# Kernel optimization log

Measured on AMD Instinct MI355X. Metric: run time of the kernel, lower is better.

Reference implementation:

```python
import jax, jax.numpy as jnp
from jax import lax

D_MODEL = 1024
BATCH = 32
SEQ = 2048
DEPTH = 1
DEC_BATCH = 2
DEC_SEQ = 16384

N_Q_HEADS = 8
N_KV_HEADS = 2
HEAD_DIM = 64
ATTN_WIDTH = N_Q_HEADS * HEAD_DIM
KV_WIDTH = N_KV_HEADS * HEAD_DIM
WINDOW = 128
BLOCK = 128
ROPE_THETA = 10000.0
LRU_WIDTH = 512
LRU_BLOCKS = 8
LRU_BLOCK_DIM = LRU_WIDTH // LRU_BLOCKS
LRU_C = 8.0
CONV_WIDTH = 4
CONV_LEFT = 2
MIX_WIDTH = ATTN_WIDTH + LRU_WIDTH
IN_WIDTH = ATTN_WIDTH + 2 * KV_WIDTH + 2 * LRU_WIDTH
PEER_HEADS = 8
PEER_NKEYS = 128
PEER_EXPERTS = PEER_NKEYS * PEER_NKEYS
PEER_DKEY = 256
PEER_HALF = PEER_DKEY // 2
PEER_TOPK = 16
PEER_CHUNK = 128
PLE_DIM = 256
EPS = 1e-6


def rms_norm(x, g):
    xf = x.astype(jnp.float32)
    y = xf * lax.rsqrt(jnp.mean(xf * xf, axis=-1, keepdims=True) + EPS)
    return (y * g.astype(jnp.float32)).astype(x.dtype)


def apply_rope(t):
    seq = t.shape[1]
    half = HEAD_DIM // 2
    inv_freq = ROPE_THETA ** (-jnp.arange(half, dtype=jnp.float32) / half)
    ang = jnp.arange(seq, dtype=jnp.float32)[:, None] * inv_freq[None, :]
    cos = jnp.cos(ang)[None, :, None, :]
    sin = jnp.sin(ang)[None, :, None, :]
    tf = t.astype(jnp.float32)
    t1, t2 = tf[..., :half], tf[..., half:]
    return jnp.concatenate([t1 * cos - t2 * sin, t2 * cos + t1 * sin], axis=-1).astype(t.dtype)


def banded_window_attention(q, k, v, sink):
    b, s = q.shape[0], q.shape[1]
    nb = s // BLOCK
    grp = N_Q_HEADS // N_KV_HEADS
    qb = q.astype(jnp.float32).reshape(b, nb, BLOCK, N_KV_HEADS, grp, HEAD_DIM)

    def bands(t):
        tp = jnp.pad(t.astype(jnp.float32), ((0, 0), (BLOCK, BLOCK), (0, 0), (0, 0)))
        tp = tp.reshape(b, nb + 2, BLOCK, N_KV_HEADS, HEAD_DIM)
        return jnp.concatenate([tp[:, :-2], tp[:, 1:-1], tp[:, 2:]], axis=2)

    kb = bands(k)
    vb = bands(v)
    scores = jnp.einsum('bnqkgd,bnckd->bnkgqc', qb, kb) * (HEAD_DIM ** -0.5)
    qpos = jnp.arange(nb)[:, None] * BLOCK + jnp.arange(BLOCK)[None, :]
    kpos = (jnp.arange(nb)[:, None] - 1) * BLOCK + jnp.arange(3 * BLOCK)[None, :]
    valid = ((jnp.abs(qpos[:, :, None] - kpos[:, None, :]) <= WINDOW)
             & (kpos[:, None, :] >= 0) & (kpos[:, None, :] < s))
    scores = jnp.where(valid[None, :, None, None], scores, -jnp.inf)
    sink_l = sink.astype(jnp.float32).reshape(N_KV_HEADS, grp)[None, None, :, :, None, None]
    m = jnp.maximum(jnp.max(scores, axis=-1, keepdims=True), sink_l)
    e = jnp.exp(scores - m)
    denom = jnp.sum(e, axis=-1, keepdims=True) + jnp.exp(sink_l - m)
    out = jnp.einsum('bnkgqc,bnckd->bnqkgd', e / denom, vb)
    return out.reshape(b, s, ATTN_WIDTH)


def centred_dwconv(x, w, bias):
    y = lax.conv_general_dilated(
        x, w[:, None, :].astype(x.dtype), window_strides=(1,),
        padding=[(CONV_LEFT, CONV_WIDTH - 1 - CONV_LEFT)],
        dimension_numbers=('NWC', 'WIO', 'NWC'), feature_group_count=LRU_WIDTH)
    return y + bias.astype(x.dtype)


def linear_combine(left, right):
    a_l, h_l = left
    a_r, h_r = right
    return a_l * a_r, a_r * h_l + h_r


def rglru_scan(xc, wa, ba, wx, bx, lam):
    b, s, _ = xc.shape
    xf = xc.astype(jnp.float32)
    xb = xf.reshape(b, s, LRU_BLOCKS, LRU_BLOCK_DIM)
    gate_r = jax.nn.sigmoid(jnp.einsum('bshi,hij->bshj', xb, wa.astype(jnp.float32)).reshape(b, s, LRU_WIDTH)
                            + ba.astype(jnp.float32))
    gate_i = jax.nn.sigmoid(jnp.einsum('bshi,hij->bshj', xb, wx.astype(jnp.float32)).reshape(b, s, LRU_WIDTH)
                            + bx.astype(jnp.float32))
    log_a = LRU_C * gate_r * jax.nn.log_sigmoid(lam.astype(jnp.float32))
    a = jnp.exp(log_a)
    u = jnp.sqrt(-jnp.expm1(2.0 * log_a)) * (gate_i * xf)
    _, h = lax.associative_scan(linear_combine, (a, u), axis=1)
    return h


def peer_ffn(x, wq, keys, u_tab, v_tab):
    b, s, d = x.shape
    xt = x.reshape(-1, PEER_CHUNK, d)

    def retrieve(xc):
        q = (xc @ wq).astype(jnp.float32).reshape(PEER_CHUNK, PEER_HEADS, 2, PEER_HALF)
        sub = jnp.einsum('thpd,hpkd->thpk', q, keys.astype(jnp.float32))
        sub_s, sub_i = lax.top_k(sub, PEER_TOPK)
        cand_s = (sub_s[:, :, 0, :, None] + sub_s[:, :, 1, None, :]).reshape(PEER_CHUNK, PEER_HEADS, -1)
        cand_i = (sub_i[:, :, 0, :, None] * PEER_NKEYS + sub_i[:, :, 1, None, :]).reshape(PEER_CHUNK, PEER_HEADS, -1)
        best_s, pos = lax.top_k(cand_s, PEER_TOPK)
        idx = jnp.take_along_axis(cand_i, pos, axis=-1)
        g = jax.nn.softmax(best_s, axis=-1)
        u_e = jnp.take(u_tab, idx, axis=0).astype(jnp.float32)
        act = jax.nn.gelu(jnp.einsum('td,thkd->thk', xc.astype(jnp.float32), u_e))
        v_e = jnp.take(v_tab, idx, axis=0).astype(jnp.float32)
        return jnp.einsum('thk,thkd->td', g * act, v_e).astype(xc.dtype)

    return lax.map(retrieve, xt).reshape(b, s, d)


def setup_inputs(seed: int = 0) -> dict:
    key = jax.random.key(seed)
    ks = jax.random.split(key, 26)
    nrm = jax.random.normal
    f32 = jnp.float32
    uu = jax.random.uniform(ks[13], (DEPTH, 2, LRU_WIDTH), f32, minval=0.9, maxval=0.999)
    a0 = uu ** (1.0 / LRU_C)
    lru_lambda = jnp.log(a0) - jnp.log1p(-a0)
    return {
        'x_prompt': nrm(ks[0], (BATCH, SEQ, D_MODEL), f32),
        'x_sample': nrm(ks[1], (DEC_BATCH, DEC_SEQ, D_MODEL), f32),
        'p_prompt': nrm(ks[2], (DEPTH, BATCH, SEQ, PLE_DIM), f32),
        'p_sample': nrm(ks[3], (DEPTH, DEC_BATCH, DEC_SEQ, PLE_DIM), f32),
        'mix_norm_g': 1.0 + 0.05 * nrm(ks[4], (DEPTH, D_MODEL), f32),
        'w_in': nrm(ks[5], (DEPTH, D_MODEL, IN_WIDTH), f32) * D_MODEL ** -0.5,
        'attn_sink': 0.5 * nrm(ks[6], (DEPTH, N_Q_HEADS), f32),
        'conv_w': 0.5 * nrm(ks[7], (DEPTH, CONV_WIDTH, LRU_WIDTH), f32),
        'conv_b': 0.01 * nrm(ks[8], (DEPTH, LRU_WIDTH), f32),
        'lru_wa': nrm(ks[9], (DEPTH, 2, LRU_BLOCKS, LRU_BLOCK_DIM, LRU_BLOCK_DIM), f32) * LRU_BLOCK_DIM ** -0.5,
        'lru_ba': 0.01 * nrm(ks[10], (DEPTH, 2, LRU_WIDTH), f32),
        'lru_wx': nrm(ks[11], (DEPTH, 2, LRU_BLOCKS, LRU_BLOCK_DIM, LRU_BLOCK_DIM), f32) * LRU_BLOCK_DIM ** -0.5,
        'lru_bx': 0.01 * nrm(ks[12], (DEPTH, 2, LRU_WIDTH), f32),
        'lru_lambda': lru_lambda,
        'attn_out_norm_g': 1.0 + 0.05 * nrm(ks[14], (DEPTH, ATTN_WIDTH), f32),
        'lru_out_norm_g': 1.0 + 0.05 * nrm(ks[15], (DEPTH, LRU_WIDTH), f32),
        'w_out': nrm(ks[16], (DEPTH, MIX_WIDTH, D_MODEL), f32) * MIX_WIDTH ** -0.5,
        'ffn_norm_g': 1.0 + 0.05 * nrm(ks[17], (DEPTH, D_MODEL), f32),
        'peer_wq': nrm(ks[18], (DEPTH, D_MODEL, PEER_HEADS * PEER_DKEY), f32) * D_MODEL ** -0.5,
        'peer_keys': nrm(ks[19], (DEPTH, PEER_HEADS, 2, PEER_NKEYS, PEER_HALF), f32) * PEER_HALF ** -0.5,
        'peer_u': nrm(ks[20], (DEPTH, PEER_EXPERTS, D_MODEL), f32) * D_MODEL ** -0.5,
        'peer_v': 0.3 * nrm(ks[21], (DEPTH, PEER_EXPERTS, D_MODEL), f32),
        'ple_norm_g': 1.0 + 0.05 * nrm(ks[22], (DEPTH, D_MODEL), f32),
        'ple_w_gate': nrm(ks[23], (DEPTH, D_MODEL, D_MODEL), f32) * D_MODEL ** -0.5,
        'ple_w_proj': nrm(ks[24], (DEPTH, PLE_DIM, D_MODEL), f32) * PLE_DIM ** -0.5,
        'final_norm_g': 1.0 + 0.05 * nrm(ks[25], (D_MODEL,), f32),
    }


def reference(x_prompt, x_sample, p_prompt, p_sample, mix_norm_g, w_in, attn_sink, conv_w, conv_b,
              lru_wa, lru_ba, lru_wx, lru_bx, lru_lambda, attn_out_norm_g, lru_out_norm_g, w_out,
              ffn_norm_g, peer_wq, peer_keys, peer_u, peer_v, ple_norm_g, ple_w_gate, ple_w_proj,
              final_norm_g):
    o1 = ATTN_WIDTH
    o2 = o1 + KV_WIDTH
    o3 = o2 + KV_WIDTH
    o4 = o3 + LRU_WIDTH

    def encoder(x, p):
        h = x
        b, s, _ = x.shape
        for l in range(DEPTH):
            xn = rms_norm(h, mix_norm_g[l])
            z = xn @ w_in[l]
            q, k, v, xr, gr = jnp.split(z, [o1, o2, o3, o4], axis=-1)
            q = apply_rope(q.reshape(b, s, N_Q_HEADS, HEAD_DIM))
            k = apply_rope(k.reshape(b, s, N_KV_HEADS, HEAD_DIM))
            v = v.reshape(b, s, N_KV_HEADS, HEAD_DIM)
            attn = banded_window_attention(q, k, v, attn_sink[l]).astype(h.dtype)
            xc = centred_dwconv(xr, conv_w[l], conv_b[l])
            h_fwd = rglru_scan(xc, lru_wa[l, 0], lru_ba[l, 0], lru_wx[l, 0], lru_bx[l, 0], lru_lambda[l, 0])
            h_bwd = jnp.flip(rglru_scan(jnp.flip(xc, axis=1), lru_wa[l, 1], lru_ba[l, 1], lru_wx[l, 1],
                                        lru_bx[l, 1], lru_lambda[l, 1]), axis=1)
            lru = (jax.nn.gelu(gr.astype(jnp.float32)) * (h_fwd + h_bwd)).astype(h.dtype)
            merged = jnp.concatenate([rms_norm(attn, attn_out_norm_g[l]), rms_norm(lru, lru_out_norm_g[l])], axis=-1)
            h = h + merged @ w_out[l]
            h = h + peer_ffn(rms_norm(h, ffn_norm_g[l]), peer_wq[l], peer_keys[l], peer_u[l], peer_v[l])
            gate = jax.nn.sigmoid(rms_norm(h, ple_norm_g[l]) @ ple_w_gate[l])
            h = h + gate * (p[l] @ ple_w_proj[l])
        return rms_norm(h, final_norm_g)

    y_prompt = encoder(x_prompt, p_prompt)
    y_sample = encoder(x_sample, p_sample)
    return (y_prompt, y_sample)
```

## Files before the change

kernel.hip:

```cpp
#include <hip/hip_runtime.h>
#include <hip/hip_cooperative_groups.h>
#include <cstdio>
#include <cstdint>
namespace cg = cooperative_groups;

typedef unsigned short bf16_t;
typedef __bf16 bf16x8 __attribute__((ext_vector_type(8)));
typedef __bf16 bf16x2v __attribute__((ext_vector_type(2)));
typedef float f32x4 __attribute__((ext_vector_type(4)));
typedef float f32x16 __attribute__((ext_vector_type(16)));
typedef float f32x2 __attribute__((ext_vector_type(2)));

constexpr int NT = 98304;
constexpr int NTP = 65536;
constexpr float EPS = 1e-6f;
constexpr int LDS_BYTES = 147456;
constexpr int NTHREADS = 512;
#define REP_GEMM 1
#define REP_MIX 1
#define REP_PEER 1

constexpr size_t MiB = 1ull << 20;
constexpr size_t OFF_R0 = 0;
constexpr size_t OFF_R1 = 192 * MiB;
// ... 217 lines not shown

__device__ __forceinline__ void phase_prep(const P& p, const int wv) {
    const int gtid = blockIdx.x * NTHREADS + opaque_tid(wv), gstride = gridDim.x * NTHREADS;
    const int lane = gtid & 63, gw = gtid >> 6, nw = gstride >> 6;
    char* ws = p.ws;
    {
        const float* g = p.mix_g;
        prep_wT(p.w_in, (bf16_t*)(ws + OFF_WIN), 1024, 1792, gtid, gstride,
                [](int n) { if (n >= 640) return n; int pp = n & 63; return (n & ~63) + (pp >> 5) * 16 + ((pp >> 4) & 1) * 32 + (pp & 15); },
                [g](int k) { return g[k]; });
    }
    {
        const float *ga = p.attn_g, *gl = p.lru_g;
        prep_wT(p.w_out, (bf16_t*)(ws + OFF_WOUT), 1024, 1024, gtid, gstride, [](int n) { return n; },
                [ga, gl](int k) { return k < 512 ? ga[k] : gl[k - 512]; });
    }
    {
        const float* g = p.ffn_g;
        prep_wT(p.peer_wq, (bf16_t*)(ws + OFF_WQ), 1024, 2048, gtid, gstride, [](int n) { return n; }, [g](int k) { return g[k]; });
    }
    {
        const float* g = p.ple_g;
        prep_wT(p.ple_wg, (bf16_t*)(ws + OFF_WG), 1024, 1024, gtid, gstride, [](int n) { return n; }, [g](int k) { return g[k]; });
    }
    prep_wT(p.ple_wp, (bf16_t*)(ws + OFF_WP), 256, 1024, gtid, gstride, [](int n) { return n; }, [](int) { return 1.f; });
    {
        bf16_t* kb = (bf16_t*)(ws + OFF_KEYS);
        for (int i = gtid; i < 16 * 128 * 128 / 2; i += gstride) {
            float2 v = ((const float2*)p.peer_keys)[i];
            ((unsigned*)kb)[i] = pk2(v.x, v.y);
        }
    }
    {
        bf16_t* lw = (bf16_t*)(ws + OFF_LW);
        for (int i = gtid; i < 2 * 2 * 8 * 64 * 64; i += gstride) {
            const int e = i & 7, ln = (i >> 3) & 63, ks = (i >> 9) & 3, cb = (i >> 11) & 1, h = (i >> 12) & 7, mat = (i >> 15) & 1, dir = (i >> 16) & 1;
            const int tl = ln & 31, hf = ln >> 5;
            const int j = cb * 32 + tl;
            const int ii = 16 * ks + 8 * (e >> 2) + 4 * hf + (e & 3);
            const float* srcw = mat ? p.lru_wx : p.lru_wa;
            const float v = srcw[(((size_t)dir * 8 + h) * 64 + ii) * 64 + j];
            lw[i] = (bf16_t)(pk2(v, 0.f) & 0xffff);
        }
        float* ls = (float*)(ws + OFF_LS);
        for (int i = gtid; i < 1024; i += gstride) {
            const float lam = p.lru_lam[i];
            ls[i] = lam >= 0.f ? -log1pf(expf(-lam)) : lam - log1pf(expf(lam));
        }
    }
    {
        const float* g = p.ffn_g;
        const float4* us = (const float4*)p.peer_u;
        const float4* vs = (const float4*)p.peer_v;
        uint4* ud = (uint4*)(ws + OFF_UT);
        uint4* vd = (uint4*)(ws + OFF_VT);
        for (int i = gtid; i < 16384 * 64; i += gstride) {
            unsigned uo[4], vo[4];
#pragma unroll
            for (int q = 0; q < 4; ++q) {
                const float4 u = us[(size_t)i * 4 + q], v = vs[(size_t)i * 4 + q];
                const float4 gg = ((const float4*)g)[(i * 4 + q) & 255];
                int a = __builtin_amdgcn_cvt_pk_fp8_f32(u.x * gg.x * 64.f, u.y * gg.y * 64.f, 0, false);
                a = __builtin_amdgcn_cvt_pk_fp8_f32(u.z * gg.z * 64.f, u.w * gg.w * 64.f, a, true);
                int b = __builtin_amdgcn_cvt_pk_fp8_f32(v.x * 8.f, v.y * 8.f, 0, false);
                b = __builtin_amdgcn_cvt_pk_fp8_f32(v.z * 8.f, v.w * 8.f, b, true);
                uo[q] = (unsigned)a; vo[q] = (unsigned)b;
            }
            const int e_ = i >> 6, c16 = i & 63;
            const size_t di = ((size_t)(c16 >> 3) * 16384 + e_) * 8 + (c16 & 7);
            ud[di] = make_uint4(uo[0], uo[1], uo[2], uo[3]);
            vd[di] = make_uint4(vo[0], vo[1], vo[2], vo[3]);
        }
    }
    {
        float* sq = (float*)(ws + OFF_SSQ3);
        for (int i = gtid; i < NT; i += gstride) sq[i] = 0.f;
    }
    {
        uint2* pd = (uint2*)(ws + OFF_PB);
        for (int i = gtid; i < NT * 64; i += gstride) {
            const float4 v = i < NTP * 64 ? ((const float4*)p.p_p)[i] : ((const float4*)p.p_s)[i - NTP * 64];
            uint2 a; a.x = pk2(v.x, v.y); a.y = pk2(v.z, v.w);
            pd[i] = a;
        }
    }
    {
        bf16_t* xb = (bf16_t*)(ws + OFF_XB);
        float* rs1 = (float*)(ws + OFF_RS1);
        for (int tok = gw; tok < NT; tok += nw) {
            const float4* xr = (const float4*)(tok < NTP ? p.x_p + (size_t)tok * 1024 : p.x_s + (size_t)(tok - NTP) * 1024);
            float s = 0.f;
            uint2* od = (uint2*)(xb + (size_t)tok * 1024);
#pragma unroll
            for (int j = 0; j < 4; ++j) {
                const float4 v = xr[lane + 64 * j];
                s += v.x * v.x + v.y * v.y + v.z * v.z + v.w * v.w;
                uint2 a; a.x = pk2(v.x, v.y); a.y = pk2(v.z, v.w);
                od[lane + 64 * j] = a;
            }
            s = wave_sum(s);
            if (lane == 0) rs1[tok] = frsq(s * (1.f / 1024.f) + EPS);
        }
    }
}

__device__ __forceinline__ void phase_inproj(const P& p, char* shm, const int wv) {
    char* ws = p.ws;
    const bf16_t* XB = (const bf16_t*)(ws + OFF_XB);
    const bf16_t* W = (const bf16_t*)(ws + OFF_WIN);
    const float* RS1 = (const float*)(ws + OFF_RS1);
    bf16_t* Q = (bf16_t*)(ws + OFF_Q);
    bf16_t* KB = (bf16_t*)(ws + OFF_KB);
    bf16_t* VB = (bf16_t*)(ws + OFF_VB);
    bf16_t* XR = (bf16_t*)(ws + OFF_XR);
    bf16_t* GR = (bf16_t*)(ws + OFF_GR);
    auto epi = [=](int row, int col, f32x4 v0, f32x4 v1) {
        const float rs = RS1[row];
        v0 *= rs; v1 *= rs;
        if (col < 640) {
            const int pos = tok_pos(row);
            const int d0 = ((col & 63) >> 5) * 16 + (col & 15);
            f32x4 o0, o1;
#pragma unroll
            for (int j = 0; j < 4; ++j) {
                const float invf = exp2f(-(float)(d0 + j) * 0.41524101186092029f);
                const float ang = (float)pos * invf;
                const float nrev = rintf(ang * 0.15915494309189535f);
                float rr = fmaf(-nrev, 6.28125f, ang);
                rr = fmaf(-nrev, 0.0019353071795864769f, rr);
                const float cs = __cosf(rr), sn = __sinf(rr);
                o0[j] = v0[j] * cs - v1[j] * sn;
                o1[j] = v1[j] * cs + v0[j] * sn;
            }
            if (col < 512) {
                o0 *= 0.125f; o1 *= 0.125f;
                bf16_t* dst = Q + (size_t)row * 512 + (col & ~63) + d0;
                st4bf(dst, o0); st4bf(dst + 32, o1);
            } else {
                bf16_t* dst = KB + (size_t)row * 128 + ((col - 512) & ~63) + d0;
                st4bf(dst, o0); st4bf(dst + 32, o1);
            }
        } else if (col < 768) {
            bf16_t* dst = VB + (size_t)row * 128 + (col - 640);
            st4bf(dst, v0); st4bf(dst + 16, v1);
        } else if (col < 1280) {
            bf16_t* dst = XR + (size_t)row * 512 + (col - 768);
            st4bf(dst, v0); st4bf(dst + 16, v1);
        } else {
            bf16_t* dst = GR + (size_t)row * 512 + (col - 1280);
            f32x4 g0, g1;
#pragma unroll
            for (int j = 0; j < 4; ++j) { g0[j] = gelu_tanh(v0[j]); g1[j] = gelu_tanh(v1[j]); }
            st4bf(dst, g0); st4bf(dst + 16, g1);
        }
    };
    int pm, pn;
    for (int i = 0; gemm_next(i, 7, 384 * 7, pm, pn); ++i) gemm_tile(XB, W, 1024, pm * 256, pn * 256, shm, wv, epi);
}

__device__ __forceinline__ void attn_unit(const P& p, char* shm, int unit, const int wv) {
    char* ws = p.ws;
    const int blk = unit >> 1, kvh = unit & 1;
    int c, nc; tile_seq(blk, c, nc);
    const int g0 = blk * 128;
    bf16_t* Ks = (bf16_t*)shm;
    bf16_t* Vt = (bf16_t*)(shm + 55296);
    const bf16_t* KB = (const bf16_t*)(ws + OFF_KB);
    const bf16_t* VB = (const bf16_t*)(ws + OFF_VB);
    const bf16_t* Q = (const bf16_t*)(ws + OFF_Q);
    bf16_t* AT = (bf16_t*)(ws + OFF_AT);
    const int tid = opaque_tid(wv), w = tid >> 6, lane = tid & 63, half = lane >> 5, tl = lane & 31;
    __syncthreads();
    for (int item = tid; item < 384 * 8; item += NTHREADS) {
        const int key = item % 384, part = item / 384;
        const int ch = key >> 7;
        if ((ch == 0 && c == 0) || (ch == 2 && c == nc - 1)) continue;
        const size_t tok = (size_t)(g0 - 128 + key);
        const uint4 kv = *(const uint4*)(KB + tok * 128 + kvh * 64 + part * 8);
        *(uint4*)(Ks + key * 72 + part * 8) = kv;
        const uint4 vv = *(const uint4*)(VB + tok * 128 + kvh * 64 + part * 8);
        bf16_t* vd = Vt + (part * 8) * 388 + key;
        vd[0 * 388] = (bf16_t)(vv.x & 0xffff); vd[1 * 388] = (bf16_t)(vv.x >> 16);
        vd[2 * 388] = (bf16_t)(vv.y & 0xffff); vd[3 * 388] = (bf16_t)(vv.y >> 16);
        vd[4 * 388] = (bf16_t)(vv.z & 0xffff); vd[5 * 388] = (bf16_t)(vv.z >> 16);
        vd[6 * 388] = (bf16_t)(vv.w & 0xffff); vd[7 * 388] = (bf16_t)(vv.w >> 16);
    }
    __syncthreads();
    for (int it = 0; it < 2; ++it) {
        const int task = w + 8 * it;
        const int qhl = task & 3, rg = task >> 2;
        const int hq = kvh * 4 + qhl;
        const int qrow = rg * 32 + tl;
        const bf16_t* qp = Q + (size_t)(g0 + qrow) * 512 + hq * 64 + half * 8;
        bf16x8 qf[4];
#pragma unroll
        for (int ks = 0; ks < 4; ++ks) qf[ks] = *(const bf16x8*)(qp + ks * 16);
        float m = p.sink[hq];
        float l = half == 0 ? 1.f : 0.f;
        f32x16 O0, O1;
#pragma unroll
        for (int i = 0; i < 16; ++i) { O0[i] = 0.f; O1[i] = 0.f; }
        for (int ch = 0; ch < 3; ++ch) {
            if ((ch == 0 && c == 0) || (ch == 2 && c == nc - 1)) continue;
            f32x16 S[4];
#pragma unroll
            for (int kb = 0; kb < 4; ++kb) {
#pragma unroll
                for (int i = 0; i < 16; ++i) S[kb][i] = 0.f;
#pragma unroll
                for (int ks = 0; ks < 4; ++ks) {
                    const bf16x8 kf = *(const bf16x8*)(Ks + (ch * 128 + kb * 32 + tl) * 72 + ks * 16 + half * 8);
                    S[kb] = __builtin_amdgcn_mfma_f32_32x32x16_bf16(kf, qf[ks], S[kb], 0, 0, 0);
                }
            }
            float mx = -INFINITY;
#pragma unroll
            for (int kb = 0; kb < 4; ++kb)
#pragma unroll
                for (int i = 0; i < 16; ++i) {
                    const int kk = kb * 32 + 8 * (i >> 2) + 4 * half + (i & 3);
                    const bool valid = (ch == 1) || (ch == 0 ? kk >= qrow : kk <= qrow);
                    const float s = valid ? S[kb][i] : -INFINITY;
                    S[kb][i] = s;
                    mx = fmaxf(mx, s);
                }
            mx = fmaxf(mx, xor32(mx, lane));
            const float mn = fmaxf(m, mx);
            const float alpha = fexp(m - mn);
            m = mn;
            float ps = 0.f;
#pragma unroll
            for (int kb = 0; kb < 4; ++kb)
#pragma unroll
                for (int i = 0; i < 16; ++i) {
                    const float pv = fexp(S[kb][i] - mn);
                    S[kb][i] = pv;
                    ps += pv;
                }
            l = l * alpha + ps;
#pragma unroll
            for (int i = 0; i < 16; ++i) { O0[i] *= alpha; O1[i] *= alpha; }
#pragma unroll
            for (int kb = 0; kb < 4; ++kb)
#pragma unroll
                for (int s2 = 0; s2 < 2; ++s2) {
                    uint4 pw;
                    pw.x = pk2(S[kb][8 * s2 + 0], S[kb][8 * s2 + 1]); pw.y = pk2(S[kb][8 * s2 + 2], S[kb][8 * s2 + 3]);
                    pw.z = pk2(S[kb][8 * s2 + 4], S[kb][8 * s2 + 5]); pw.w = pk2(S[kb][8 * s2 + 6], S[kb][8 * s2 + 7]);
                    const bf16x8 pf = __builtin_bit_cast(bf16x8, pw);
                    const bf16_t* vp = Vt + tl * 388 + ch * 128 + kb * 32 + 16 * s2 + 4 * half;
                    uint4 vw;
                    uint2 a0 = *(const uint2*)vp, a1 = *(const uint2*)(vp + 8);
                    vw.x = a0.x; vw.y = a0.y; vw.z = a1.x; vw.w = a1.y;
                    O0 = __builtin_amdgcn_mfma_f32_32x32x16_bf16(__builtin_bit_cast(bf16x8, vw), pf, O0, 0, 0, 0);
                    const bf16_t* vp1 = vp + 32 * 388;
                    a0 = *(const uint2*)vp1; a1 = *(const uint2*)(vp1 + 8);
                    vw.x = a0.x; vw.y = a0.y; vw.z = a1.x; vw.w = a1.y;
                    O1 = __builtin_amdgcn_mfma_f32_32x32x16_bf16(__builtin_bit_cast(bf16x8, vw), pf, O1, 0, 0, 0);
                }
        }
        const float lt = l + xor32(l, lane);
        const float inv = frcp(lt);
        bf16_t* op = AT + (size_t)(g0 + qrow) * 512 + hq * 64 + 4 * half;
#pragma unroll
        for (int i4 = 0; i4 < 4; ++i4) {
            f32x4 a, b;
#pragma unroll
            for (int q = 0; q < 4; ++q) { a[q] = O0[4 * i4 + q] * inv; b[q] = O1[4 * i4 + q] * inv; }
            st4bf(op + 8 * i4, a);
            st4bf(op + 32 + 8 * i4, b);
        }
    }
}

#define WAVE_LDS_FENCE() asm volatile("s_waitcnt lgkmcnt(0)" ::: "memory")
template <bool FINAL>
__device__ __forceinline__ void lru_unit(const P& p, char* shm, int blk, const int wv) {
    char* ws = p.ws;
    int c, nc; tile_seq(blk, c, nc);
    const int g0 = blk * 128;
    const int seq_lo = g0 - c * 128, seq_hi = seq_lo + nc * 128;
    const int tid = opaque_tid(wv), w = wv, lane = tid & 63, half = lane >> 5, tl = lane & 31;
    float* abuf = (float*)shm + w * (2 * 32 * 68);
    float* ubuf = abuf + 32 * 68;
    bf16_t* xt = (bf16_t*)abuf;
    float* ssq = (float*)(shm + 139264);
    const bf16_t* XR = (const bf16_t*)(ws + OFF_XR);
    const bf16_t* GR = (const bf16_t*)(ws + OFF_GR);
    const bf16_t* LW = (const bf16_t*)(ws + OFF_LW);
    const float* LS = (const float*)(ws + OFF_LS);
    float* AGG = (float*)(ws + OFF_AGG);
    bf16_t* HF = (bf16_t*)(ws + OFF_HF);
    bf16_t* MRG = (bf16_t*)(ws + OFF_MRG);
    const int chn = w * 64 + lane;
    __syncthreads();
    if (FINAL) {
        if (tid < 32) ssq[tid] = 0.f;
        __syncthreads();
    }
    for (int dir = 0; dir < 2; ++dir) {
        float h = 0.f, Ap = 1.f;
        if (FINAL) {
            if (dir == 0) {
                for (int cc = 0; cc < c; ++cc) {
                    const int tile = blk - c + cc;
                    const float A_ = AGG[(size_t)(tile * 2 + 0) * 1024 + chn], H_ = AGG[(size_t)(tile * 2 + 0) * 1024 + 512 + chn];
                    h = A_ * h + H_;
                }
            } else {
                for (int cc = nc - 1; cc > c; --cc) {
                    const int tile = blk - c + cc;
                    const float A_ = AGG[(size_t)(tile * 2 + 1) * 1024 + chn], H_ = AGG[(size_t)(tile * 2 + 1) * 1024 + 512 + chn];
                    h = A_ * h + H_;
                }
            }
        }
        for (int ibi = 0; ibi < 4; ++ibi) {
            const int ib = dir ? 3 - ibi : ibi;
            const int t0 = g0 + ib * 32;
            WAVE_LDS_FENCE();
#pragma unroll
            for (int i = 0; i < 5; ++i) {
                const int rowi = (lane >> 3) + 8 * i;
                const int tt = t0 - 2 + rowi;
                uint4 v = make_uint4(0u, 0u, 0u, 0u);
                if (tt >= seq_lo && tt < seq_hi) v = *(const uint4*)(XR + (size_t)tt * 512 + w * 64 + (lane & 7) * 8);
                uint2* d = (uint2*)(xt + rowi * 68 + (lane & 7) * 8);
                d[0] = make_uint2(v.x, v.y); d[1] = make_uint2(v.z, v.w);
            }
            WAVE_LDS_FENCE();
            float xcv[4][8];
#pragma unroll
            for (int ks = 0; ks < 4; ++ks)
#pragma unroll
                for (int grp = 0; grp < 2; ++grp) {
                    const int cl = 16 * ks + 8 * grp + 4 * half;
                    const int cb4 = w * 64 + cl;
                    f32x4 a = *(const f32x4*)(p.conv_b + cb4);
#pragma unroll
                    for (int j = 0; j < 4; ++j) {
                        const f32x4 xv = ld4bf(xt + (tl + j) * 68 + cl);
                        const f32x4 wv4 = *(const f32x4*)(p.conv_w + j * 512 + cb4);
                        a += wv4 * xv;
                    }
#pragma unroll
                    for (int q = 0; q < 4; ++q) xcv[ks][grp * 4 + q] = a[q];
                }
            bf16x8 xb[4];
#pragma unroll
            for (int ks = 0; ks < 4; ++ks) {
                uint4 pw;
                pw.x = pk2(xcv[ks][0], xcv[ks][1]); pw.y = pk2(xcv[ks][2], xcv[ks][3]);
                pw.z = pk2(xcv[ks][4], xcv[ks][5]); pw.w = pk2(xcv[ks][6], xcv[ks][7]);
                xb[ks] = __builtin_bit_cast(bf16x8, pw);
            }
            WAVE_LDS_FENCE();
#pragma unroll
            for (int cb = 0; cb < 2; ++cb) {
                f32x16 aa, ax;
#pragma unroll
                for (int i = 0; i < 16; ++i) { aa[i] = 0.f; ax[i] = 0.f; }
#pragma unroll
                for (int ks = 0; ks < 4; ++ks) {
                    const bf16x8 wa = *(const bf16x8*)(LW + ((size_t)((((dir * 2 + 0) * 8 + w) * 2 + cb) * 4 + ks) * 64 + lane) * 8);
                    const bf16x8 wx = *(const bf16x8*)(LW + ((size_t)((((dir * 2 + 1) * 8 + w) * 2 + cb) * 4 + ks) * 64 + lane) * 8);
                    aa = __builtin_amdgcn_mfma_f32_32x32x16_bf16(wa, xb[ks], aa, 0, 0, 0);
                    ax = __builtin_amdgcn_mfma_f32_32x32x16_bf16(wx, xb[ks], ax, 0, 0, 0);
                }
#pragma unroll
                for (int r4 = 0; r4 < 4; ++r4) {
                    const int j0 = cb * 32 + 8 * r4 + 4 * half;
                    const int ch4 = w * 64 + j0;
                    const f32x4 ba4 = *(const f32x4*)(p.lru_ba + dir * 512 + ch4);
                    const f32x4 bx4 = *(const f32x4*)(p.lru_bx + dir * 512 + ch4);
                    const f32x4 ls4 = *(const f32x4*)(LS + dir * 512 + ch4);
                    f32x4 av, uv;
#pragma unroll
                    for (int q = 0; q < 4; ++q) {
                        const int r = 4 * r4 + q;
                        const float xcval = xcv[2 * cb + (r4 >> 1)][4 * (r4 & 1) + q];
                        const float rgate = sigmoidf_(aa[r] + ba4[q]);
                        const float igate = sigmoidf_(ax[r] + bx4[q]);
                        const float la = 8.f * rgate * ls4[q];
                        av[q] = fexp(la);
                        uv[q] = fsqrt(fmaxf(0.f, 1.f - av[q] * av[q])) * igate * xcval;
                    }
                    *(f32x4*)(abuf + tl * 68 + j0) = av;
                    *(f32x4*)(ubuf + tl * 68 + j0) = uv;
                }
            }
            WAVE_LDS_FENCE();
            float val[32];
#pragma unroll
            for (int tt = 0; tt < 32; ++tt) {
                const int tloc = dir ? 31 - tt : tt;
                const float a = abuf[tloc * 68 + lane], u = ubuf[tloc * 68 + lane];
                h = a * h + u;
                Ap *= a;
                if (FINAL) {
                    const size_t off = (size_t)(t0 + tloc) * 512 + chn;
                    if (dir == 0) {
                        HF[off] = (bf16_t)(pk2(h, 0.f) & 0xffff);
                    } else {
                        const float hf = bf1(HF[off]);
                        const float gg = bf1(GR[off]);
                        const float v = gg * (hf + h);
                        val[tt] = v;
                        abuf[tloc * 68 + lane] = v;
                    }
                }
            }
            if (FINAL && dir == 1) {
                WAVE_LDS_FENCE();
                {
                    float s = 0.f;
#pragma unroll
                    for (int q = 0; q < 8; ++q) {
                        const f32x4 v4 = *(const f32x4*)(abuf + tl * 68 + half * 32 + q * 4);
                        s += v4[0] * v4[0] + v4[1] * v4[1] + v4[2] * v4[2] + v4[3] * v4[3];
                    }
                    atomicAdd(&ssq[tl], s);
                }
                __syncthreads();
#pragma unroll
                for (int tt = 0; tt < 32; ++tt) {
                    const int tloc = 31 - tt;
                    const float rs = frsq(ssq[tloc] * (1.f / 512.f) + EPS);
                    MRG[(size_t)(t0 + tloc) * 1024 + 512 + chn] = (bf16_t)(pk2(val[tt] * rs, 0.f) & 0xffff);
                }
                __syncthreads();
                if (tid < 32) ssq[tid] = 0.f;
                __syncthreads();
            }
        }
        if (!FINAL) {
            AGG[(size_t)(blk * 2 + dir) * 1024 + chn] = Ap;
            AGG[(size_t)(blk * 2 + dir) * 1024 + 512 + chn] = h;
        }
    }
}

__device__ __forceinline__ void score_unit(const P& p, char* shm, int unit, const int wv) {
    char* ws = p.ws;
    const int sp = unit & 15, tg = unit >> 4;
    const int tid = opaque_tid(wv), w = tid >> 6, lane = tid & 63, fr = lane & 15, fq = lane >> 4;
    bf16_t* KL = (bf16_t*)shm;
    const bf16_t* KEYS = (const bf16_t*)(ws + OFF_KEYS) + (size_t)sp * 16384;
    const bf16_t* QP = (const bf16_t*)(ws + OFF_QP);
    float* SUBS = (float*)(ws + OFF_SUBS);
    __syncthreads();
    for (int i = tid; i < 2048; i += NTHREADS) {
        const int r = i >> 4, cpart = i & 15;
        *(uint4*)(KL + r * 136 + cpart * 8) = *(const uint4*)(KEYS + r * 128 + cpart * 8);
    }
    __syncthreads();
    for (int tt = 0; tt < 8; ++tt) {
        const int gb = (tg * 8 + tt) * 128 + w * 16;
        bf16x8 af[4];
#pragma unroll
        for (int ks = 0; ks < 4; ++ks) af[ks] = *(const bf16x8*)(QP + (size_t)(gb + fr) * 2048 + sp * 128 + ks * 32 + fq * 8);
        float v[4][8];
#pragma unroll
        for (int nb = 0; nb < 8; ++nb) {
            f32x4 acc = {0.f, 0.f, 0.f, 0.f};
#pragma unroll
            for (int ks = 0; ks < 4; ++ks) {
                const bf16x8 bf = *(const bf16x8*)(KL + (nb * 16 + fr) * 136 + ks * 32 + fq * 8);
                acc = __builtin_amdgcn_mfma_f32_16x16x32_bf16(af[ks], bf, acc, 0, 0, 0);
            }
#pragma unroll
            for (int i = 0; i < 4; ++i) v[i][nb] = __uint_as_float((__float_as_uint(acc[i]) & ~127u) | (unsigned)(nb * 16 + fr));
        }
        float keep[4] = {0.f, 0.f, 0.f, 0.f};
        for (int r = 0; r < 16; ++r) {
#pragma unroll
            for (int i = 0; i < 4; ++i) {
                float lm = v[i][0];
#pragma unroll
                for (int nb = 1; nb < 8; ++nb) lm = fmaxf(lm, v[i][nb]);
                const float rm = row_max16(lm);
                keep[i] = (fr == r) ? rm : keep[i];
#pragma unroll
                for (int nb = 0; nb < 8; ++nb) v[i][nb] = (v[i][nb] == rm) ? -INFINITY : v[i][nb];
            }
        }
#pragma unroll
        for (int i = 0; i < 4; ++i) SUBS[(size_t)(gb + 4 * fq + i) * 256 + sp * 16 + fr] = keep[i];
    }
}

__device__ __forceinline__ void phase_stage2(const P& p, const int wv) {
    char* ws = p.ws;
    const float* SUBS = (const float*)(ws + OFF_SUBS);
    int* PIDX = (int*)(ws + OFF_PIDX);
    float* PS = (float*)(ws + OFF_PS);
    const int gtid = blockIdx.x * NTHREADS + opaque_tid(wv), gstride = gridDim.x * NTHREADS;
    for (int idx = gtid; idx < NT * 8; idx += gstride) {
        const int tok = idx >> 3, hh = idx & 7;
        const float* s0p = SUBS + (size_t)tok * 256 + hh * 32;
        const float* s1p = s0p + 16;
        float s0[16], s1[16];
#pragma unroll
        for (int i = 0; i < 4; ++i) {
            const f32x4 a = *(const f32x4*)(s0p + 4 * i), b = *(const f32x4*)(s1p + 4 * i);
#pragma unroll
            for (int q = 0; q < 4; ++q) { s0[4 * i + q] = a[q]; s1[4 * i + q] = b[q]; }
        }
        float L[16];
#pragma unroll
        for (int i = 0; i < 16; ++i) L[i] = -INFINITY;
#pragma unroll
        for (int a = 0; a < 16; ++a)
#pragma unroll
            for (int b = 0; b < 16; ++b) {
                if ((a + 1) * (b + 1) <= 16) {
                    float nv = __uint_as_float((__float_as_uint(s0[a] + s1[b]) & ~255u) | (unsigned)(a * 16 + b));
#pragma unroll
                    for (int i = 0; i < 16; ++i) {
                        const float hi = fmaxf(L[i], nv);
                        nv = fminf(L[i], nv);
                        L[i] = hi;
                    }
                }
            }
        int ids[16];
#pragma unroll
        for (int k = 0; k < 16; ++k) {
            const unsigned code = __float_as_uint(L[k]) & 255u;
            const unsigned i0 = __float_as_uint(s0p[code >> 4]) & 127u;
            const unsigned i1 = __float_as_uint(s1p[code & 15]) & 127u;
            ids[k] = (int)(i0 * 128 + i1);
        }
        int* pi = PIDX + (size_t)tok * 128;
        f32x4* pf = (f32x4*)(PS + (size_t)tok * 128 + hh * 16);
#pragma unroll
        for (int k = 0; k < 16; ++k) pi[k * 8 + hh] = ids[k];
#pragma unroll
        for (int i = 0; i < 4; ++i) pf[i] = f32x4{L[4 * i], L[4 * i + 1], L[4 * i + 2], L[4 * i + 3]};
    }
}

__device__ __forceinline__ void unpack8(const uint4 w, float* f) {
    f[0] = bflo(w.x); f[1] = bfhi(w.x); f[2] = bflo(w.y); f[3] = bfhi(w.y);
    f[4] = bflo(w.z); f[5] = bfhi(w.z); f[6] = bflo(w.w); f[7] = bfhi(w.w);
}
__device__ __forceinline__ unsigned xcc_id() { return (unsigned)__builtin_amdgcn_s_getreg((3 << 11) | 20) & 0xFu; }
__device__ __forceinline__ float dpp_ror8(float v) {
    return __int_as_float(__builtin_amdgcn_update_dpp(0, __float_as_int(v), 0x128, 0xf, 0xf, true));
}
__device__ __forceinline__ float swz_x4(float v) { return __int_as_float(__builtin_amdgcn_ds_swizzle(__float_as_int(v), 0x101F)); }
__device__ __forceinline__ float swz_x16(float v) { return __int_as_float(__builtin_amdgcn_ds_swizzle(__float_as_int(v), 0x401F)); }

__device__ __forceinline__ void gather_item_a(const P& p, const int s, const int chunk, const int w, const int lane) {
    char* ws = p.ws;
    const bf16_t* H1B = (const bf16_t*)(ws + OFF_H1B);
    const int* PIDX = (const int*)(ws + OFF_PIDX);
    bf16_t* PART = (bf16_t*)(ws + OFF_PART);
    const int i8 = lane & 7, gq = lane >> 3;
    const unsigned char* UT = (const unsigned char*)(ws + OFF_UT) + (size_t)s * (16384 * 128) + i8 * 16;
    const bool b0 = (lane & 1) != 0, b1 = (lane & 2) != 0, b2 = (lane & 4) != 0;
    const int tok0 = chunk * 64 + w * 8;
    int4 idA[4], idB[4];
    uint4 UU[2][8], XQ[2][2];
#define LD_IDS(di, tk) do { const int4* ip_ = (const int4*)(PIDX + (size_t)(tk) * 128 + gq * 16); \
        _Pragma("unroll") for (int q_ = 0; q_ < 4; ++q_) di[q_] = ip_[q_]; } while (0)
#define LD_X(buf, tk) do { const uint4* hp_ = (const uint4*)(H1B + (size_t)(tk) * 1024 + s * 128 + i8 * 16); XQ[buf][0] = hp_[0]; XQ[buf][1] = hp_[1]; } while (0)
#define LD_U(buf, ia, ib) do { const int e_[8] = {ia.x, ia.y, ia.z, ia.w, ib.x, ib.y, ib.z, ib.w}; \
        _Pragma("unroll") for (int g_ = 0; g_ < 8; ++g_) UU[buf][g_] = *(const uint4*)(UT + ((size_t)e_[g_] << 7)); } while (0)
    LD_IDS(idA, tok0);
    LD_X(0, tok0);
    LD_U(0, idA[0], idA[1]);
    LD_IDS(idB, tok0 + 1);
#pragma unroll
    for (int j = 0; j < 8; ++j) {
        const int tok = tok0 + j;
        LD_U(1, idA[2], idA[3]);
        if (j < 7) LD_X((j + 1) & 1, tok + 1);
        __builtin_amdgcn_sched_barrier(0);
        float xs[16];
        unpack8(XQ[j & 1][0], xs); unpack8(XQ[j & 1][1], xs + 8);
        float d[16];
#pragma unroll
        for (int hf = 0; hf < 2; ++hf) {
            if (hf == 1) {
                if (j < 7) LD_U(0, idB[0], idB[1]);
                __builtin_amdgcn_sched_barrier(0);
            }
#pragma unroll
            for (int g = 0; g < 8; ++g) {
                const uint4 u4 = UU[hf][g];
                const unsigned wd[4] = {u4.x, u4.y, u4.z, u4.w};
                f32x2 d2 = {0.f, 0.f}, d3 = {0.f, 0.f};
#pragma unroll
                for (int q = 0; q < 4; ++q) {
                    const f32x2 lo = __builtin_amdgcn_cvt_pk_f32_fp8((int)wd[q], false);
                    const f32x2 hi = __builtin_amdgcn_cvt_pk_f32_fp8((int)wd[q], true);
                    const f32x2 xlo = {xs[q * 4 + 0], xs[q * 4 + 1]};
                    const f32x2 xhi = {xs[q * 4 + 2], xs[q * 4 + 3]};
                    d2 = lo * xlo + d2;
                    d3 = hi * xhi + d3;
                }
                d[hf * 8 + g] = (d2.x + d2.y) + (d3.x + d3.y);
            }
        }
        float t8[8], t4[4], t2[2];
#pragma unroll
        for (int q = 0; q < 8; ++q) {
            const float keep = b0 ? d[8 + q] : d[q], send = b0 ? d[q] : d[8 + q];
            t8[q] = keep + dppf(send, 0);
        }
#pragma unroll
        for (int q = 0; q < 4; ++q) {
            const float keep = b1 ? t8[4 + q] : t8[q], send = b1 ? t8[q] : t8[4 + q];
            t4[q] = keep + dppf(send, 1);
        }
#pragma unroll
        for (int q = 0; q < 2; ++q) {
            const float keep = b2 ? t4[2 + q] : t4[q], send = b2 ? t4[q] : t4[2 + q];
            t2[q] = keep + swz_x4(send);
        }
        const int itb = (b0 ? 8 : 0) + (b1 ? 4 : 0) + (b2 ? 2 : 0);
        *(unsigned*)(PART + ((size_t)tok * 8 + s) * 128 + gq * 16 + itb) = pk2(t2[0], t2[1]);
        if (j < 7) {
#pragma unroll
            for (int q = 0; q < 4; ++q) idA[q] = idB[q];
        }
        if (j < 6) LD_IDS(idB, tok + 2);
    }
#undef LD_IDS
#undef LD_X
#undef LD_U
}

__device__ __forceinline__ void gather_item_b(const P& p, const int s, const int chunk, const int w, const int lane) {
    char* ws = p.ws;
    const bf16_t* H1B = (const bf16_t*)(ws + OFF_H1B);
    const int* PIDX = (const int*)(ws + OFF_PIDX);
    const float* WGT = (const float*)(ws + OFF_WGT);
    bf16_t* H2B = (bf16_t*)(ws + OFF_H2B);
    float* SSQ3 = (float*)(ws + OFF_SSQ3);
    const int i8 = lane & 7, gq = lane >> 3;
    const unsigned char* VT = (const unsigned char*)(ws + OFF_VT) + (size_t)s * (16384 * 128) + i8 * 16;
    const bool b5 = (lane & 32) != 0, b4 = (lane & 16) != 0, b3 = (lane & 8) != 0;
    const int dloc = s * 128 + i8 * 16 + (b5 ? 8 : 0) + (b4 ? 4 : 0) + (b3 ? 2 : 0);
    const int tok0 = chunk * 64 + w * 8;
    int4 idA[4], idB[4];
    f32x4 wgA[4], wgB[4];
    uint4 VV[2][8];
#define LD_IW(di, dw, tk) do { const int4* ip_ = (const int4*)(PIDX + (size_t)(tk) * 128 + gq * 16); const f32x4* wp_ = (const f32x4*)(WGT + (size_t)(tk) * 128 + gq * 16); \
        _Pragma("unroll") for (int q_ = 0; q_ < 4; ++q_) { di[q_] = ip_[q_]; dw[q_] = wp_[q_]; } } while (0)
#define LD_V(buf, ia, ib) do { const int e_[8] = {ia.x, ia.y, ia.z, ia.w, ib.x, ib.y, ib.z, ib.w}; \
        _Pragma("unroll") for (int g_ = 0; g_ < 8; ++g_) VV[buf][g_] = *(const uint4*)(VT + ((size_t)e_[g_] << 7)); } while (0)
    LD_IW(idA, wgA, tok0);
    LD_V(0, idA[0], idA[1]);
    LD_IW(idB, wgB, tok0 + 1);
#pragma unroll
    for (int j = 0; j < 8; ++j) {
        const int tok = tok0 + j;
        LD_V(1, idA[2], idA[3]);
        const unsigned hw = *(const unsigned*)(H1B + (size_t)tok * 1024 + dloc);
        __builtin_amdgcn_sched_barrier(0);
        f32x2 acc[8];
#pragma unroll
        for (int q = 0; q < 8; ++q) acc[q] = f32x2{0.f, 0.f};
#pragma unroll
        for (int hf = 0; hf < 2; ++hf) {
            if (hf == 1) {
                if (j < 7) LD_V(0, idB[0], idB[1]);
                __builtin_amdgcn_sched_barrier(0);
            }
#pragma unroll
            for (int g = 0; g < 8; ++g) {
                const uint4 v4 = VV[hf][g];
                const unsigned wd[4] = {v4.x, v4.y, v4.z, v4.w};
                const float wsc = wgA[hf * 2 + (g >> 2)][g & 3];
                const f32x2 w2 = {wsc, wsc};
#pragma unroll
                for (int q = 0; q < 4; ++q) {
                    const f32x2 lo = __builtin_amdgcn_cvt_pk_f32_fp8((int)wd[q], false);
                    const f32x2 hi = __builtin_amdgcn_cvt_pk_f32_fp8((int)wd[q], true);
                    acc[2 * q] = lo * w2 + acc[2 * q];
                    acc[2 * q + 1] = hi * w2 + acc[2 * q + 1];
                }
            }
        }
        float a16[16];
#pragma unroll
        for (int q = 0; q < 8; ++q) { a16[2 * q] = acc[q].x; a16[2 * q + 1] = acc[q].y; }
        float t8[8], t4[4], t2[2];
#pragma unroll
        for (int q = 0; q < 8; ++q) {
            const float keep = b5 ? a16[8 + q] : a16[q], send = b5 ? a16[q] : a16[8 + q];
            t8[q] = keep + xor32(send, lane);
        }
#pragma unroll
        for (int q = 0; q < 4; ++q) {
            const float keep = b4 ? t8[4 + q] : t8[q], send = b4 ? t8[q] : t8[4 + q];
            t4[q] = keep + swz_x16(send);
        }
#pragma unroll
        for (int q = 0; q < 2; ++q) {
            const float keep = b3 ? t4[2 + q] : t4[q], send = b3 ? t4[q] : t4[2 + q];
            t2[q] = keep + dpp_ror8(send);
        }
        const float o0 = bflo(hw) + t2[0], o1 = bfhi(hw) + t2[1];
        *(unsigned*)(H2B + (size_t)tok * 1024 + dloc) = pk2(o0, o1);
        const float sq = wave_sum(o0 * o0 + o1 * o1);
        if (lane == 0) atomicAdd(SSQ3 + tok, sq);
        if (j < 7) {
#pragma unroll
            for (int q = 0; q < 4; ++q) { idA[q] = idB[q]; wgA[q] = wgB[q]; }
        }
        if (j < 6) LD_IW(idB, wgB, tok + 2);
    }
#undef LD_IW
#undef LD_V
}

template <int PASS>
__device__ __forceinline__ void phase_gather_sliced(const P& p, char* shm, const int wv) {
    const int tid = opaque_tid(wv), w = wv, lane = tid & 63;
    unsigned* q = (unsigned*)(p.ws + OFF_CTL) + 16 + PASS * 8;
    volatile int* sh = (volatile int*)(shm + 139392);
    const int home = (int)(xcc_id() & 7u);
    constexpr int NCH = NT / 64;
    for (int k = 0; k < 8; ++k) {
        const int s = (home + k) & 7;
        __syncthreads();
        if (tid == 0) sh[0] = (int)__hip_atomic_fetch_add(q + s, 1u, __ATOMIC_RELAXED, __HIP_MEMORY_SCOPE_AGENT);
        __syncthreads();
        int cur = sh[0];
        while (cur < NCH) {
            __syncthreads();
            if (tid == 0) sh[0] = (int)__hip_atomic_fetch_add(q + s, 1u, __ATOMIC_RELAXED, __HIP_MEMORY_SCOPE_AGENT);
            if (PASS == 0) gather_item_a(p, s, cur, w, lane); else gather_item_b(p, s, cur, w, lane);
            __syncthreads();
            cur = sh[0];
        }
    }
}

__device__ __forceinline__ void phase_gather_mid(const P& p, const int wv) {
    char* ws = p.ws;
    const int tid = opaque_tid(wv), w = wv, lane = tid & 63;
    const int gw = blockIdx.x * 8 + w, nw = gridDim.x * 8;
    const bf16_t* H1B = (const bf16_t*)(ws + OFF_H1B);
    const bf16_t* PART = (const bf16_t*)(ws + OFF_PART);
    const float* PS = (const float*)(ws + OFF_PS);
    float* WGT = (float*)(ws + OFF_WGT);
    for (int tok = gw; tok < NT; tok += nw) {
        const uint4* hp = (const uint4*)(H1B + (size_t)tok * 1024);
        float xf[16];
        unpack8(hp[lane], xf); unpack8(hp[64 + lane], xf + 8);
        float s = 0.f;
#pragma unroll
        for (int i = 0; i < 16; ++i) s += xf[i] * xf[i];
        s = wave_sum(s);
        const float rs2 = frsq(s * (1.f / 1024.f) + EPS);
        float wout[2];
        int pos[2];
#pragma unroll
        for (int hsel = 0; hsel < 2; ++hsel) {
            const int e = lane + 64 * hsel;
            const int ppos = (e & 15) * 8 + (e >> 4);
            float d = 0.f;
#pragma unroll
            for (int sl = 0; sl < 8; ++sl) d += bf1(PART[((size_t)tok * 8 + sl) * 128 + ppos]);
            const float sc = PS[(size_t)tok * 128 + e] * rs2;
            const float m = row_max16(sc);
            const float pe = fexp(sc - m);
            const float g = pe * frcp(row_sum16(pe));
            wout[hsel] = g * gelu_tanh(d * rs2 * (1.f / 64.f)) * 0.125f;
            pos[hsel] = ppos;
        }
        WGT[(size_t)tok * 128 + pos[0]] = wout[0];
        WGT[(size_t)tok * 128 + pos[1]] = wout[1];
    }
}

__global__ void __launch_bounds__(NTHREADS, 2) mega(P p) {
    extern __shared__ __attribute__((aligned(1024))) char shm[];
    cg::grid_group grid = cg::this_grid();
    char* ws = p.ws;
    const int wv = __builtin_amdgcn_readfirstlane((int)(threadIdx.x >> 6));
    const int w = wv;
    const int gw = blockIdx.x * 8 + w, nw = gridDim.x * 8;
// ... 159 lines not shown
```

Baseline: 6.063 ms.

## Presort per-lane scores and prefetch LRU inputs one block ahead

In the PEER top-k selection, each lane's 8 candidate scores are sorted once with a 19-comparator sorting network. Each of the 16 extraction rounds then only reads the head element and shifts the list, instead of doing an 8-way max and an 8-way compare-and-mask every round. In the LRU scan phase, the conv input rows for the next 32-token block are loaded into registers before the current block is processed, so global load latency overlaps compute. A partial unroll is also added to the cross-tile carry loop. The costs are extra register pressure and a one-off sort per lane.

```diff
diff --git a/kernel.hip b/kernel.hip
--- a/kernel.hip
+++ b/kernel.hip
@@ -543,12 +543,14 @@
         float h = 0.f, Ap = 1.f;
         if (FINAL) {
             if (dir == 0) {
+#pragma unroll 8
                 for (int cc = 0; cc < c; ++cc) {
                     const int tile = blk - c + cc;
                     const float A_ = AGG[(size_t)(tile * 2 + 0) * 1024 + chn], H_ = AGG[(size_t)(tile * 2 + 0) * 1024 + 512 + chn];
                     h = A_ * h + H_;
                 }
             } else {
+#pragma unroll 8
                 for (int cc = nc - 1; cc > c; --cc) {
                     const int tile = blk - c + cc;
                     const float A_ = AGG[(size_t)(tile * 2 + 1) * 1024 + chn], H_ = AGG[(size_t)(tile * 2 + 1) * 1024 + 512 + chn];
@@ -556,19 +558,24 @@
                 }
             }
         }
+        uint4 xpre[5];
+#define LRU_LOAD_X(tbase) do { _Pragma("unroll") for (int i = 0; i < 5; ++i) { \
+                const int tt_ = (tbase) - 2 + (lane >> 3) + 8 * i; \
+                xpre[i] = make_uint4(0u, 0u, 0u, 0u); \
+                if (tt_ >= seq_lo && tt_ < seq_hi) xpre[i] = *(const uint4*)(XR + (size_t)tt_ * 512 + w * 64 + (lane & 7) * 8); } } while (0)
+        if (!FINAL) LRU_LOAD_X(g0 + (dir ? 3 : 0) * 32);
         for (int ibi = 0; ibi < 4; ++ibi) {
             const int ib = dir ? 3 - ibi : ibi;
             const int t0 = g0 + ib * 32;
+            if (FINAL) LRU_LOAD_X(t0);
             WAVE_LDS_FENCE();
 #pragma unroll
             for (int i = 0; i < 5; ++i) {
                 const int rowi = (lane >> 3) + 8 * i;
-                const int tt = t0 - 2 + rowi;
-                uint4 v = make_uint4(0u, 0u, 0u, 0u);
-                if (tt >= seq_lo && tt < seq_hi) v = *(const uint4*)(XR + (size_t)tt * 512 + w * 64 + (lane & 7) * 8);
                 uint2* d = (uint2*)(xt + rowi * 68 + (lane & 7) * 8);
-                d[0] = make_uint2(v.x, v.y); d[1] = make_uint2(v.z, v.w);
-            }
+                d[0] = make_uint2(xpre[i].x, xpre[i].y); d[1] = make_uint2(xpre[i].z, xpre[i].w);
+            }
+            if (!FINAL && ibi < 3) LRU_LOAD_X(g0 + (dir ? 2 - ibi : ibi + 1) * 32);
             WAVE_LDS_FENCE();
             float xcv[4][8];
 #pragma unroll
@@ -712,17 +719,27 @@
 #pragma unroll
             for (int i = 0; i < 4; ++i) v[i][nb] = __uint_as_float((__float_as_uint(acc[i]) & ~127u) | (unsigned)(nb * 16 + fr));
         }
+#define CE_(a, b) do { const float hi_ = fmaxf(v[i][a], v[i][b]); const float lo_ = fminf(v[i][a], v[i][b]); v[i][a] = hi_; v[i][b] = lo_; } while (0)
+#pragma unroll
+        for (int i = 0; i < 4; ++i) {
+            CE_(0, 1); CE_(2, 3); CE_(4, 5); CE_(6, 7);
+            CE_(0, 2); CE_(1, 3); CE_(4, 6); CE_(5, 7);
+            CE_(1, 2); CE_(5, 6);
+            CE_(0, 4); CE_(1, 5); CE_(2, 6); CE_(3, 7);
+            CE_(2, 4); CE_(3, 5);
+            CE_(1, 2); CE_(3, 4); CE_(5, 6);
+        }
+#undef CE_
         float keep[4] = {0.f, 0.f, 0.f, 0.f};
         for (int r = 0; r < 16; ++r) {
 #pragma unroll
             for (int i = 0; i < 4; ++i) {
-                float lm = v[i][0];
-#pragma unroll
-                for (int nb = 1; nb < 8; ++nb) lm = fmaxf(lm, v[i][nb]);
-                const float rm = row_max16(lm);
+                const float rm = row_max16(v[i][0]);
                 keep[i] = (fr == r) ? rm : keep[i];
-#pragma unroll
-                for (int nb = 0; nb < 8; ++nb) v[i][nb] = (v[i][nb] == rm) ? -INFINITY : v[i][nb];
+                const bool win = v[i][0] == rm;
+#pragma unroll
+                for (int nb = 0; nb < 7; ++nb) v[i][nb] = win ? v[i][nb + 1] : v[i][nb];
+                v[i][7] = win ? -INFINITY : v[i][7];
             }
         }
 #pragma unroll
```

New measurement: 5.873 ms. -3.1%, faster.
